# Kernel optimization log

Hardware: AMD Instinct MI355X
Metric: run time of the kernel (lower is better)

The kernel has to match this reference:

```python
import jax, jax.numpy as jnp
from jax import lax

D_MODEL = 1024
BATCH = 8
SEQ = 4096
DEPTH = 2

HEAD_DIM = 64
MIX_HEADS = D_MODEL // HEAD_DIM
A_HEADS = MIX_HEADS // 2
B_HEADS = MIX_HEADS - A_HEADS
C_HEADS = MIX_HEADS
C_KV_HEADS = max(1, C_HEADS // 8)
A_WIDTH = A_HEADS * HEAD_DIM
B_WIDTH = B_HEADS * HEAD_DIM
C_WIDTH = C_HEADS * HEAD_DIM
C_KV_WIDTH = C_KV_HEADS * HEAD_DIM
EVEN_IN = 4 * A_WIDTH + 4 * B_WIDTH
ODD_IN = 2 * C_WIDTH + 2 * C_KV_WIDTH
DILATED_PAIRS = ((128, 1), (512, 4), (2048, 16))
MOBA_BLOCK = 256
MOBA_TOPK = 3
MOBA_QCHUNK = 32
C_WINDOW = 128
BAND_BLOCK = 128
ROPE_THETA = 10000.0
NORM_EPS = 1e-6
NEG_INF = -1e30
N_EVEN = (DEPTH + 1) // 2
N_ODD = DEPTH // 2


def rms_norm(x, g):
    xf = x.astype(jnp.float32)
    xf = xf * lax.rsqrt(jnp.mean(xf * xf, axis=-1, keepdims=True) + NORM_EPS)
    return xf.astype(x.dtype) * g


def rope_tables(seq):
    pos = jnp.arange(seq, dtype=jnp.float32)
    inv_freq = ROPE_THETA ** (-jnp.arange(0, HEAD_DIM, 2, dtype=jnp.float32) / HEAD_DIM)
    ang = pos[:, None] * inv_freq[None, :]
    ang = jnp.concatenate([ang, ang], axis=-1)
    return jnp.cos(ang), jnp.sin(ang)


def apply_rope(t, cos, sin):
    tf = t.astype(jnp.float32)
    t1, t2 = jnp.split(tf, 2, axis=-1)
    rot = jnp.concatenate([-t2, t1], axis=-1)
    return (tf * cos + rot * sin).astype(t.dtype)


def qk_prep(t, g, cos, sin):
    return apply_rope(rms_norm(t, g), cos, sin)


def to_heads(t, n_heads):
    b, s, _ = t.shape
    return t.reshape(b, s, n_heads, HEAD_DIM).transpose(0, 2, 1, 3)


def from_heads(t):
    b, h, s, d = t.shape
    return t.transpose(0, 2, 1, 3).reshape(b, s, h * d)


def split_cols(t, widths):
    parts, start = [], 0
    for w in widths:
        parts.append(t[..., start:start + w])
        start += w
    return parts


def banded_attention(q, k, v, max_dist, sinks=None):
    n, hk, g, seq, d = q.shape
    nq = -(-seq // BAND_BLOCK)
    lp = nq * BAND_BLOCK
    qb = jnp.pad(q, ((0, 0), (0, 0), (0, 0), (0, lp - seq), (0, 0))).reshape(n, hk, g, nq, BAND_BLOCK, d)
    kv_pad = ((0, 0), (0, 0), (BAND_BLOCK, lp - seq), (0, 0))

    def windows(t):
        tb = jnp.pad(t, kv_pad).reshape(n, hk, nq + 1, BAND_BLOCK, d)
        return jnp.concatenate([tb[:, :, :-1], tb[:, :, 1:]], axis=3)

    kw, vw = windows(k), windows(v)
    s = jnp.einsum('nhgcqd,nhckd->nhgcqk', qb, kw, preferred_element_type=jnp.float32) * (d ** -0.5)
    blk = jnp.arange(nq)[:, None, None]
    qi = jnp.arange(BAND_BLOCK)[None, :, None]
    kj = jnp.arange(2 * BAND_BLOCK)[None, None, :]
    dist = BAND_BLOCK + qi - kj
    kpos = (blk - 1) * BAND_BLOCK + kj
    mask = (dist >= 0) & (dist <= max_dist) & (kpos >= 0)
    s = jnp.where(mask, s, NEG_INF)
    m = jnp.max(s, axis=-1)
    if sinks is not None:
        sk = sinks.astype(jnp.float32)[None, :, :, None, None]
        m = jnp.maximum(m, sk)
    p = jnp.exp(s - m[..., None])
    l = jnp.sum(p, axis=-1)
    if sinks is not None:
        l = l + jnp.exp(sk - m)
    o = jnp.einsum('nhgcqk,nhckd->nhgcqd', p, vw.astype(jnp.float32)) / l[..., None]
    lse = m + jnp.log(l)
    o = o.reshape(n, hk, g, lp, d)[:, :, :, :seq]
    lse = lse.reshape(n, hk, g, lp)[:, :, :, :seq]
    return o, lse


def dilated_mixture_attention(q, k, v):
    b, h, seq, d = q.shape
    outs, lses = [], []
    for window, dil in DILATED_PAIRS:
        sub = seq // dil

        def to_sub(t):
            return t.reshape(b, h, sub, dil, d).transpose(0, 3, 1, 2, 4).reshape(b * dil, h, sub, d)

        o, lse = banded_attention(to_sub(q)[:, :, None], to_sub(k), to_sub(v), window // dil)
        outs.append(o[:, :, 0].reshape(b, dil, h, sub, d).transpose(0, 2, 3, 1, 4).reshape(b, h, seq, d))
        lses.append(lse[:, :, 0].reshape(b, dil, h, sub).transpose(0, 2, 3, 1).reshape(b, h, seq))
    w = jax.nn.softmax(jnp.stack(lses, axis=0), axis=0)
    return jnp.sum(w[..., None] * jnp.stack(outs, axis=0), axis=0)


def moba_attention(q, k, v):
    b, h, seq, d = q.shape
    nb = -(-seq // MOBA_BLOCK)
    sp = nb * MOBA_BLOCK
    pad = ((0, 0), (0, 0), (0, sp - seq), (0, 0))
    qp, kp, vp = jnp.pad(q, pad), jnp.pad(k, pad), jnp.pad(v, pad)
    kb = kp.reshape(b, h, nb, MOBA_BLOCK, d)
    vb = vp.reshape(b, h, nb, MOBA_BLOCK, d)
    scale = d ** -0.5
    own_blk = jnp.arange(sp) // MOBA_BLOCK
    n_sel = min(MOBA_TOPK, nb - 1)
    nc = sp // MOBA_QCHUNK

    def to_chunks(t):
        return jnp.moveaxis(t.reshape(b, h, nc, MOBA_QCHUNK, t.shape[-1]), 2, 0)

    xs = [jnp.arange(nc), to_chunks(qp)]
    if n_sel > 0:
        kmean = jnp.mean(kb.astype(jnp.float32), axis=3)
        gate = jnp.einsum('bhsd,bhnd->bhsn', qp.astype(jnp.float32), kmean)
        past = jnp.arange(nb)[None, :] < own_blk[:, None]
        gate = jnp.where(past, gate, NEG_INF)
        _, sel = lax.top_k(gate, n_sel)
        sel_valid = sel < own_blk[:, None]
        xs += [to_chunks(sel), to_chunks(sel_valid)]
    bi = jnp.arange(b)[:, None, None]
    hi = jnp.arange(h)[None, :, None]
    offs = jnp.arange(MOBA_BLOCK)

    def one_chunk(args):
        c, qc = args[0], args[1]
        qpos = c * MOBA_QCHUNK + jnp.arange(MOBA_QCHUNK)
        blk = (c * MOBA_QCHUNK) // MOBA_BLOCK
        k_own = lax.dynamic_slice_in_dim(kp, blk * MOBA_BLOCK, MOBA_BLOCK, axis=2)
        v_own = lax.dynamic_slice_in_dim(vp, blk * MOBA_BLOCK, MOBA_BLOCK, axis=2)
        s_own = jnp.einsum('bhqd,bhkd->bhqk', qc, k_own, preferred_element_type=jnp.float32) * scale
        causal = (blk * MOBA_BLOCK + offs)[None, :] <= qpos[:, None]
        s_own = jnp.where(causal, s_own, NEG_INF)
        if n_sel == 0:
            p = jax.nn.softmax(s_own, axis=-1)
            return jnp.einsum('bhqk,bhkd->bhqd', p, v_own.astype(jnp.float32))
        selc, validc = args[2], args[3]
        flat = selc.reshape(b, h, MOBA_QCHUNK * n_sel)
        k_sel = kb[bi, hi, flat].reshape(b, h, MOBA_QCHUNK, n_sel * MOBA_BLOCK, d)
        v_sel = vb[bi, hi, flat].reshape(b, h, MOBA_QCHUNK, n_sel * MOBA_BLOCK, d)
        s_sel = jnp.einsum('bhqd,bhqkd->bhqk', qc, k_sel, preferred_element_type=jnp.float32) * scale
        s_sel = jnp.where(jnp.repeat(validc, MOBA_BLOCK, axis=-1), s_sel, NEG_INF)
        p = jax.nn.softmax(jnp.concatenate([s_sel, s_own], axis=-1), axis=-1)
        nsk = n_sel * MOBA_BLOCK
        return (jnp.einsum('bhqk,bhqkd->bhqd', p[..., :nsk], v_sel.astype(jnp.float32))
                + jnp.einsum('bhqk,bhkd->bhqd', p[..., nsk:], v_own.astype(jnp.float32)))

    out = lax.map(one_chunk, tuple(xs))
    return jnp.moveaxis(out, 0, 2).reshape(b, h, sp, d)[:, :, :seq]


def sliding_window_sink_attention(q, k, v, sinks):
    b, hq, seq, d = q.shape
    g = hq // C_KV_HEADS
    o, _ = banded_attention(q.reshape(b, C_KV_HEADS, g, seq, d), k, v, C_WINDOW - 1,
                            sinks.reshape(C_KV_HEADS, g))
    return o.reshape(b, hq, seq, d)


def even_layer(x, g_norm, w_in, w_out, qn_a, kn_a, qn_b, kn_b, cos, sin):
    h = rms_norm(x, g_norm)
    proj = h @ w_in
    qa, ka, va, za, qb, kb, vb, zb = split_cols(proj, [A_WIDTH] * 4 + [B_WIDTH] * 4)
    qa = qk_prep(to_heads(qa, A_HEADS), qn_a, cos, sin)
    ka = qk_prep(to_heads(ka, A_HEADS), kn_a, cos, sin)
    qb = qk_prep(to_heads(qb, B_HEADS), qn_b, cos, sin)
    kb = qk_prep(to_heads(kb, B_HEADS), kn_b, cos, sin)
    oa = dilated_mixture_attention(qa, ka, to_heads(va, A_HEADS))
    ob = moba_attention(qb, kb, to_heads(vb, B_HEADS))
    y = from_heads(jnp.concatenate([oa, ob], axis=1)).astype(x.dtype)
    z = jnp.concatenate([za, zb], axis=-1)
    return x + (y * jax.nn.silu(z)) @ w_out


def odd_layer(x, g_norm, w_in, w_out, qn_c, kn_c, sinks, cos, sin):
    h = rms_norm(x, g_norm)
    proj = h @ w_in
    qc, kc, vc, zc = split_cols(proj, [C_WIDTH, C_KV_WIDTH, C_KV_WIDTH, C_WIDTH])
    qc = qk_prep(to_heads(qc, C_HEADS), qn_c, cos, sin)
    kc = qk_prep(to_heads(kc, C_KV_HEADS), kn_c, cos, sin)
    oc = sliding_window_sink_attention(qc, kc, to_heads(vc, C_KV_HEADS), sinks)
    y = from_heads(oc).astype(x.dtype)
    return x + (y * jax.nn.silu(zc)) @ w_out


def setup_inputs(seed: int = 0) -> dict:
    key = jax.random.key(seed)
    ks = jax.random.split(key, 16)

    def normal(k, shape, scale):
        return jax.random.normal(k, shape, jnp.float32) * scale

    def gain(k, shape):
        return 1.0 + 0.05 * jax.random.normal(k, shape, jnp.float32)

    return {
        'x': normal(ks[0], (BATCH, SEQ, D_MODEL), 1.0),
        'norm_even': gain(ks[1], (N_EVEN, D_MODEL)),
        'w_in_even': normal(ks[2], (N_EVEN, D_MODEL, EVEN_IN), D_MODEL ** -0.5),
        'w_out_even': normal(ks[3], (N_EVEN, A_WIDTH + B_WIDTH, D_MODEL), (A_WIDTH + B_WIDTH) ** -0.5),
        'qnorm_a': gain(ks[4], (N_EVEN, HEAD_DIM)),
        'knorm_a': gain(ks[5], (N_EVEN, HEAD_DIM)),
        'qnorm_b': gain(ks[6], (N_EVEN, HEAD_DIM)),
        'knorm_b': gain(ks[7], (N_EVEN, HEAD_DIM)),
        'norm_odd': gain(ks[8], (N_ODD, D_MODEL)),
        'w_in_odd': normal(ks[9], (N_ODD, D_MODEL, ODD_IN), D_MODEL ** -0.5),
        'w_out_odd': normal(ks[10], (N_ODD, C_WIDTH, D_MODEL), C_WIDTH ** -0.5),
        'qnorm_c': gain(ks[11], (N_ODD, HEAD_DIM)),
        'knorm_c': gain(ks[12], (N_ODD, HEAD_DIM)),
        'sinks_c': normal(ks[13], (N_ODD, C_HEADS), 1.0),
    }


def reference(x, norm_even, w_in_even, w_out_even, qnorm_a, knorm_a, qnorm_b, knorm_b,
              norm_odd, w_in_odd, w_out_odd, qnorm_c, knorm_c, sinks_c):
    cos, sin = rope_tables(x.shape[1])
    for layer in range(DEPTH):
        i = layer // 2
        if layer % 2 == 0:
            x = even_layer(x, norm_even[i], w_in_even[i], w_out_even[i],
                           qnorm_a[i], knorm_a[i], qnorm_b[i], knorm_b[i], cos, sin)
        else:
            x = odd_layer(x, norm_odd[i], w_in_odd[i], w_out_odd[i],
                          qnorm_c[i], knorm_c[i], sinks_c[i], cos, sin)
    return x
```

## Files before the change

### kernel.hip

```cpp
#include <hip/hip_runtime.h>
#include <hip/hip_cooperative_groups.h>
#include <cstdio>
#include <cstdint>
namespace cg = cooperative_groups;
namespace pg8 {
#define PG8_LAS __attribute__((address_space(3)))
typedef unsigned short bf16_t;
typedef short bf16x8 __attribute__((ext_vector_type(8)));
typedef float f32x4 __attribute__((ext_vector_type(4)));
typedef unsigned u32x4 __attribute__((ext_vector_type(4)));
constexpr int BM = 256, BK = 64, HALF = 128, HTB = HALF * BK * 2  , STAGE_BYTES = 8 * HTB, NXCD = 8, WGM = 8;

__host__ __device__ __forceinline__ int lds_byte(int r, int c) { const int st = (r >> 4) * 2 + (c >> 5), rr = r & 15, cc = c & 31, ob = rr * 64 + cc * 2; return st * 1024 + (ob ^ (((ob >> 9) & 1) << 5)); }
__host__ __device__ __forceinline__ void stage_rc(int b, int& R, int& C) { const int st = b / 1024, sb = b % 1024, swz = sb ^ (((sb >> 9) & 1) << 5); R = (st >> 1) * 16 + swz / 64; C = (st & 1) * 32 + (swz % 64) / 2; }
__host__ __device__ __forceinline__ int perm32(int rho) { const int n = rho >> 4, i = rho & 15; return 8 * (i >> 2) + 4 * n + (i & 3); }

struct Unit { int pm, pn; };
struct Gemm { const bf16_t* A; const bf16_t* Bt; int M, N, K; };

struct StaticOrder {
    int nM, nN, nwg, G, c;
    __host__ __device__ void init(int M, int N, int G_, int c_) { nM = M / BM; nN = N / BM; nwg = nM * nN; G = G_; c = c_; }
    __host__ __device__ bool next(int i, Unit& u) const {
        const long L = (long)i * G + c; if (L >= nwg) return false;
// ... 97 lines not shown
        }
        if constexpr (ALIGN_EPI) { if (wr == 0) PG8_BAR; }
        if constexpr (!Epi::AFTER_DRAIN) { E(acc, cur, wr, wc, fr, fq); S.done(cur); }
        if (!has_next) break;
#pragma unroll
        for (int a = 0; a < 2; ++a)
#pragma unroll
            for (int b = 0; b < 2; ++b)
#pragma unroll
                for (int m = 0; m < 4; ++m)
#pragma unroll
                    for (int n = 0; n < 2; ++n) acc[a][b][m][n] = (f32x4){0.f, 0.f, 0.f, 0.f};
        cur = nxt; cA = nA; cB = nB; ++ui;
        if constexpr (ALIGN_EPI) { if (wr == 1) PG8_BAR; }
    }
    PG8_WAIT_V(0);
    if constexpr (!ALIGN_EPI) { if (wr == 0) PG8_BAR; }
    PG8_BAR;
    if constexpr (Epi::AFTER_DRAIN) { E.fused(acc, cur, wr, wc, fr, fq, lds, wid, lane); S.done(cur); }
#undef PG8_SA
#undef PG8_SB
#undef PG8_STAGE
#undef PG8_LDA
#undef PG8_LDB
#undef PG8_MMA
#undef PG8_WAIT_V
#undef PG8_WAIT_L
#undef PG8_BAR
#undef PG8_SCHED
}
}

using pg8::bf16_t; using pg8::bf16x8; using pg8::f32x4; using pg8::u32x4; using pg8::Unit;
typedef float f32x16 __attribute__((ext_vector_type(16)));
typedef short s16x4 __attribute__((ext_vector_type(4)));
typedef unsigned u32x2 __attribute__((ext_vector_type(2)));
typedef float f32x2 __attribute__((ext_vector_type(2)));
#define DI __device__ __forceinline__
#define LAS __attribute__((address_space(3)))

constexpr int BATCH = 8, SEQ = 4096, DM = 1024, NTOK = BATCH * SEQ;
constexpr int N_IN0 = 4096, N_IN1 = 2304;
constexpr float NORM_EPS = 1e-6f;
constexpr float SC_LOG2 = 0.125f * 1.44269504088896341f;
constexpr float NEGBIG = -1e30f;
constexpr int NTHREADS = 512;
#ifndef PH_MASK
#define PH_MASK 0x7f
#endif
#ifndef PROBE_REP
#define PROBE_REP 0
#endif
#define NREP(k) (((PROBE_REP >> (k)) & 1) ? 2 : 1)
constexpr int LDS_BYTES = 131072 + 8192;

constexpr size_t MiB = 1u << 20;
constexpr size_t WS_BT0 = 0 * MiB, WS_BT1 = 8 * MiB, WS_BT2 = 10 * MiB, WS_BT3 = 15 * MiB;
constexpr size_t WS_BAR = 17 * MiB + 512 * 1024;
constexpr size_t WS_GAINS = 17 * MiB;
constexpr size_t WS_RSTD0 = 18 * MiB, WS_CS = 19 * MiB, WS_KMP = 20 * MiB, WS_SSQ = 21 * MiB;
constexpr size_t WS_XB = 32 * MiB;
constexpr size_t WS_Y = 32 * MiB;
constexpr size_t WS_QA = 96 * MiB, WS_KA = 128 * MiB, WS_VTA = 160 * MiB, WS_QB = 192 * MiB, WS_KB = 224 * MiB, WS_VTB = 256 * MiB;
constexpr size_t WS_ZS = 288 * MiB;
constexpr size_t WS_X1 = 352 * MiB;
constexpr size_t WS_X1B = 96 * MiB;
constexpr size_t WS_QC = 160 * MiB, WS_KC = 224 * MiB, WS_VTC = 232 * MiB, WS_ZS1 = 240 * MiB;
constexpr size_t WS_EXO = 352 * MiB, WS_EXL = 416 * MiB;
constexpr size_t WS_END = 480 * MiB;

struct Params {
    const float* x; const float* norm_even; const float* w_in_even; const float* w_out_even;
    const float* qn_a; const float* kn_a; const float* qn_b; const float* kn_b;
    const float* norm_odd; const float* w_in_odd; const float* w_out_odd; const float* qn_c; const float* kn_c; const float* sinks;
    float* out; unsigned char* ws;
};

typedef __bf16 bf16v2 __attribute__((ext_vector_type(2)));
DI unsigned cvt_pk(float lo, float hi) { const f32x2 v = {lo, hi}; return __builtin_bit_cast(unsigned, __builtin_convertvector(v, bf16v2)); }
DI float bf_lo(unsigned u) { return __uint_as_float(u << 16); }
DI float bf_hi(unsigned u) { return __uint_as_float(u & 0xffff0000u); }

DI void p0_weight_tile(LAS float* tile, const float* W, bf16_t* Bt, int N, const float* g, bool permute, int t) {
    const int tid = threadIdx.x;
    const int ntn = N / 64, k0 = (t / ntn) * 64, n0 = (t % ntn) * 64;
    {
        const int n = tid & 63, kr = tid >> 6;
#pragma unroll
        for (int i = 0; i < 8; ++i) { const int k = kr + 8 * i; tile[k * 65 + n] = W[(size_t)(k0 + k) * N + n0 + n] * (g ? g[k0 + k] : 1.0f); }
    }
    __syncthreads();
    {
        const int nn = tid >> 3, ks = tid & 7;
        const int nlog = n0 + nn;
        const int c = permute ? ((nlog & ~255) | (((nlog >> 5) & 1) << 7) | (((nlog >> 6) & 3) << 5) | (nlog & 31)) : nlog;
        float v[8];
#pragma unroll
        for (int i = 0; i < 8; ++i) v[i] = tile[(ks * 8 + i) * 65 + nn];
        u32x4 w; w.x = cvt_pk(v[0], v[1]); w.y = cvt_pk(v[2], v[3]); w.z = cvt_pk(v[4], v[5]); w.w = cvt_pk(v[6], v[7]);
        *(u32x4*)(Bt + (size_t)c * 1024 + k0 + ks * 8) = w;
    }
    __syncthreads();
}

DI void sincos_d(double x, double& s, double& c) {
    const double kq = __builtin_rint(x * 0.63661977236758134308);
    double r = __builtin_fma(-kq, 1.57079632679489655800e+00, x); r = __builtin_fma(-kq, 6.12323399573676603587e-17, r);
// ... 172 lines not shown
};

struct EpiOut {
    static constexpr bool PERM = true, AFTER_DRAIN = false;
    const float* resid; float* out; bf16_t* xb; float* ssq;
    __device__ __forceinline__ void operator()(const f32x4 (&acc)[2][2][4][2], const Unit& u, int wr, int wc, int fr, int fq) const {
        const int col0 = u.pn * 256 + wc * 32 + 8 * fq, rowbase = u.pm * 256 + wr * 64 + fr;
#pragma unroll
        for (int ai = 0; ai < 2; ++ai)
#pragma unroll
            for (int m = 0; m < 4; ++m) {
                const int row = rowbase + ai * 128 + m * 16; const size_t off = (size_t)row * DM + col0;
                float q = 0.f;
#pragma unroll
                for (int bj = 0; bj < 2; ++bj) {
                    const f32x4 r0 = *(const f32x4*)(resid + off + bj * 128), r1 = *(const f32x4*)(resid + off + bj * 128 + 4);
                    const f32x4 o0 = r0 + acc[ai][bj][m][0], o1 = r1 + acc[ai][bj][m][1];
                    *(f32x4*)(out + off + bj * 128) = o0; *(f32x4*)(out + off + bj * 128 + 4) = o1;
                    if (xb) {
                        u32x4 w; w.x = cvt_pk(o0[0], o0[1]); w.y = cvt_pk(o0[2], o0[3]); w.z = cvt_pk(o1[0], o1[1]); w.w = cvt_pk(o1[2], o1[3]);
                        *(u32x4*)(xb + off + bj * 128) = w;
                        q += (o0[0] * o0[0] + o0[1] * o0[1]) + (o0[2] * o0[2] + o0[3] * o0[3]) + (o1[0] * o1[0] + o1[1] * o1[1]) + (o1[2] * o1[2] + o1[3] * o1[3]);
                    }
                }
                if (xb) { q += __shfl_xor(q, 16); q += __shfl_xor(q, 32); if (fq == 0) ssq[(size_t)row * 16 + u.pn * 4 + wc] = q; }
            }
    }
};

#define MFMA32(a, b, c) __builtin_amdgcn_mfma_f32_32x32x16_bf16((a), (b), (c), 0, 0, 0)
constexpr int TROW = 144;
constexpr int TBUF = 2 * 32 * TROW;
struct TileRegs { u32x4 k[4]; u32x4 v[4]; };
struct ASt { f32x16 o0, o1; float l; };
struct QT { bf16x8 qf[4]; ASt st; };

DI void qt_init(QT& t, const bf16_t* qrow, int h) {
    const bf16x8* qp = (const bf16x8*)qrow;
#pragma unroll
    for (int ks = 0; ks < 4; ++ks) t.qf[ks] = qp[2 * ks + h];
#pragma unroll
    for (int i = 0; i < 16; ++i) { t.st.o0[i] = 0.f; t.st.o1[i] = 0.f; }
    t.st.l = 0.f;
}

DI void tile_gload(TileRegs& t, const bf16_t* K, const bf16_t* V, int kbase, int kstride, int lane) {
    const int row0 = lane >> 3, ch = lane & 7;
#pragma unroll
    for (int i = 0; i < 4; ++i) {
        const unsigned off = (unsigned)((kbase + kstride * (row0 + 8 * i)) * 128 + ch * 16);
        t.k[i] = *(const u32x4*)((const unsigned char*)K + off); t.v[i] = *(const u32x4*)((const unsigned char*)V + off);
    }
}
DI void tile_lds_write(LAS unsigned char* buf, const TileRegs& t, int lane) {
    const int row0 = lane >> 3, ch = lane & 7;
#pragma unroll
    for (int i = 0; i < 4; ++i) {
        const int off = (row0 + 8 * i) * TROW + ch * 16;
        *(LAS u32x4*)(buf + off) = t.k[i]; *(LAS u32x4*)(buf + 32 * TROW + off) = t.v[i];
    }
}
DI void load_kfrag(bf16x8 (&kf)[4], LAS unsigned char* buf, int lane) {
    const int r = lane & 31, h = lane >> 5;
#pragma unroll
    for (int ks = 0; ks < 4; ++ks) kf[ks] = *(const LAS bf16x8*)(buf + r * TROW + (2 * ks + h) * 16);
}
DI void load_vfrag(bf16x8 (&vf)[2][2], LAS unsigned char* buf, int lane) {
    const int h = lane >> 5, q = (lane & 15) >> 2, p = lane & 3, blk = (lane >> 4) & 1;
    LAS unsigned char* vb = buf + 32 * TROW + (4 * h + q) * TROW + 32 * blk + 8 * p;
#pragma unroll
    for (int dt = 0; dt < 2; ++dt)
#pragma unroll
        for (int s2 = 0; s2 < 2; ++s2) {
            const s16x4 lo = __builtin_amdgcn_ds_read_tr16_b64_v4i16((LAS s16x4*)(vb + (16 * s2) * TROW + 64 * dt));
            const s16x4 hi4 = __builtin_amdgcn_ds_read_tr16_b64_v4i16((LAS s16x4*)(vb + (16 * s2 + 8) * TROW + 64 * dt));
            vf[dt][s2] = __builtin_shufflevector(lo, hi4, 0, 1, 2, 3, 4, 5, 6, 7);
        }
}
DI void qk_mfma(f32x16& s, const bf16x8 (&kf)[4], const bf16x8 (&qf)[4]) {
#pragma unroll
    for (int i = 0; i < 16; ++i) s[i] = 0.f;
#pragma unroll
    for (int ks = 0; ks < 4; ++ks) s = MFMA32(kf[ks], qf[ks], s);
}
DI void softmax_p(ASt& st, f32x16& s, int dist0, int kstride, int hi, bool lane_ok, bool elem) {
    if (elem) {
        int d0 = dist0; asm volatile("" : "+v"(d0));
#pragma unroll
        for (int i = 0; i < 16; ++i) {
            const unsigned dist = (unsigned)(d0 - kstride * ((i & 3) + 8 * (i >> 2)));
            s[i] = (dist <= (unsigned)hi) ? s[i] : NEGBIG;
        }
    }
    float ps0 = 0.f, ps1 = 0.f;
#pragma unroll
    for (int i = 0; i < 16; i += 2) { s[i] = __builtin_amdgcn_exp2f(s[i]); s[i + 1] = __builtin_amdgcn_exp2f(s[i + 1]); ps0 += s[i]; ps1 += s[i + 1]; }
    st.l += lane_ok ? (ps0 + ps1) : 0.f;
}
DI void pv_mfma(ASt& st, const f32x16& s, const bf16x8 (&vf)[2][2]) {
#pragma unroll
    for (int s2 = 0; s2 < 2; ++s2) {
        u32x4 p;
        p.x = cvt_pk(s[8 * s2 + 0], s[8 * s2 + 1]); p.y = cvt_pk(s[8 * s2 + 2], s[8 * s2 + 3]);
        p.z = cvt_pk(s[8 * s2 + 4], s[8 * s2 + 5]); p.w = cvt_pk(s[8 * s2 + 6], s[8 * s2 + 7]);
        const bf16x8 pb = __builtin_bit_cast(bf16x8, p);
        st.o0 = MFMA32(vf[0][s2], pb, st.o0);
        st.o1 = MFMA32(vf[1][s2], pb, st.o1);
    }
}
DI void pack_p(bf16x8 (&pb)[2], const f32x16& s, bool lane_ok) {
    const unsigned lm = lane_ok ? 0xffffffffu : 0u;
#pragma unroll
    for (int s2 = 0; s2 < 2; ++s2) {
        u32x4 p;
        p.x = cvt_pk(s[8 * s2 + 0], s[8 * s2 + 1]) & lm; p.y = cvt_pk(s[8 * s2 + 2], s[8 * s2 + 3]) & lm;
        p.z = cvt_pk(s[8 * s2 + 4], s[8 * s2 + 5]) & lm; p.w = cvt_pk(s[8 * s2 + 6], s[8 * s2 + 7]) & lm;
        pb[s2] = __builtin_bit_cast(bf16x8, p);
    }
}
DI bf16x8 load_vfrag1(LAS unsigned char* vb, int dt, int s2) {
    const s16x4 lo = __builtin_amdgcn_ds_read_tr16_b64_v4i16((LAS s16x4*)(vb + (16 * s2) * TROW + 64 * dt));
    const s16x4 hi4 = __builtin_amdgcn_ds_read_tr16_b64_v4i16((LAS s16x4*)(vb + (16 * s2 + 8) * TROW + 64 * dt));
    return __builtin_shufflevector(lo, hi4, 0, 1, 2, 3, 4, 5, 6, 7);
}
DI void core2(QT& a, QT& b, LAS unsigned char* buf, int dist0a, int dist0b, int kstride, int hi, bool elem, bool oka, bool okb, float m0, int lane) {
    const int r = lane & 31, h = lane >> 5;
    f32x16 sa, sb;
    {
        const float c = -m0;
        const f32x16 cinit = {c, c, c, c, c, c, c, c, c, c, c, c, c, c, c, c};
        const bf16x8 kf = *(const LAS bf16x8*)(buf + r * TROW + h * 16); sa = MFMA32(kf, a.qf[0], cinit); sb = MFMA32(kf, b.qf[0], cinit);
    }
#pragma unroll
    for (int ks = 1; ks < 4; ++ks) { const bf16x8 kf = *(const LAS bf16x8*)(buf + r * TROW + (2 * ks + h) * 16); sa = MFMA32(kf, a.qf[ks], sa); sb = MFMA32(kf, b.qf[ks], sb); }
    LAS unsigned char* vb = buf + 32 * TROW + (4 * h + ((lane & 15) >> 2)) * TROW + 32 * ((lane >> 4) & 1) + 8 * (lane & 3);
    softmax_p(a.st, sa, dist0a, kstride, hi, oka, elem);
    {
        bf16x8 pa[2]; pack_p(pa, sa, oka);
#pragma unroll
        for (int s2 = 0; s2 < 2; ++s2) {
            const bf16x8 v0 = load_vfrag1(vb, 0, s2), v1 = load_vfrag1(vb, 1, s2);
            a.st.o0 = MFMA32(v0, pa[s2], a.st.o0); a.st.o1 = MFMA32(v1, pa[s2], a.st.o1);
        }
    }
    softmax_p(b.st, sb, dist0b, kstride, hi, okb, elem);
    {
        bf16x8 pb[2]; pack_p(pb, sb, okb);
#pragma unroll
        for (int s2 = 0; s2 < 2; ++s2) {
            const bf16x8 v0 = load_vfrag1(vb, 0, s2), v1 = load_vfrag1(vb, 1, s2);
            b.st.o0 = MFMA32(v0, pb[s2], b.st.o0); b.st.o1 = MFMA32(v1, pb[s2], b.st.o1);
        }
    }
}
DI bool band_all_ok(int dist0, int kstride, int hi, int h) {
    const int d_first = dist0 + kstride * 4 * h, d_last = d_first - 31 * kstride;
    return (d_last >= 0) && (d_first <= hi);
}
DI void band2(QT& a, QT& b, LAS unsigned char* buf, int dist0a, int dist0b, int kstride, int hi, int who, float m0, int lane) {
    const bool oka = who != 1, okb = who != 0;
    const bool allok = (!oka || band_all_ok(dist0a, kstride, hi, lane >> 5)) && (!okb || band_all_ok(dist0b, kstride, hi, lane >> 5));
    const bool elem = __builtin_amdgcn_ballot_w64(!allok) != 0ull;
    core2(a, b, buf, dist0a, dist0b, kstride, hi, elem, oka, okb, m0, lane);
}

DI void attn_finish(ASt& st, float sink_l2, float m0, const bf16_t* zs, bf16_t* y, size_t rowoff  , int h) {
    float l = st.l + __shfl_xor(st.l, 32);
    l += (sink_l2 > -1e29f) ? __builtin_amdgcn_exp2f(sink_l2 - m0) : 0.f;
    const float inv = 1.0f / l;
#pragma unroll
    for (int dt = 0; dt < 2; ++dt)
#pragma unroll
        for (int g = 0; g < 4; ++g) {
            const size_t off = rowoff + 32 * dt + 8 * g + 4 * h;
            const u32x2 z = *(const u32x2*)(zs + off);
            const float v0 = (dt ? st.o1[4 * g + 0] : st.o0[4 * g + 0]) * inv * bf_lo(z.x);
            const float v1 = (dt ? st.o1[4 * g + 1] : st.o0[4 * g + 1]) * inv * bf_hi(z.x);
            const float v2 = (dt ? st.o1[4 * g + 2] : st.o0[4 * g + 2]) * inv * bf_lo(z.y);
            const float v3 = (dt ? st.o1[4 * g + 3] : st.o0[4 * g + 3]) * inv * bf_hi(z.y);
            u32x2 w; w.x = cvt_pk(v0, v1); w.y = cvt_pk(v2, v3);
            *(u32x2*)(y + off) = w;
        }
}

DI void attn_a_y(unsigned char* ws, LAS unsigned char* buf, int bh, int t0, int lane) {
    const int r = lane & 31, h = lane >> 5;
    const bf16_t* Q = (const bf16_t*)(ws + WS_QA) + (size_t)bh * SEQ * 64;
    const bf16_t* K = (const bf16_t*)(ws + WS_KA) + (size_t)bh * SEQ * 64;
    const bf16_t* V = (const bf16_t*)(ws + WS_VTA) + (size_t)bh * SEQ * 64;
    const int qpa = t0 + r, qpb = qpa + 32;
    const float m0 = ((const float*)(ws + WS_GAINS))[400];
    QT a, b; qt_init(a, Q + (size_t)qpa * 64, h); qt_init(b, Q + (size_t)qpb * 64, h);
    TileRegs tr;
    int T = (t0 >= 128) ? 0 : (128 - t0) / 32;
    tile_gload(tr, K, V, t0 - 128 + 32 * T, 1, lane);
    for (;;) {
        tile_lds_write(buf, tr, lane);
        const bool have = (T + 1) < 6;
        if (have) tile_gload(tr, K, V, t0 - 128 + 32 * (T + 1), 1, lane);
        const int kb = t0 - 128 + 32 * T;
        band2(a, b, buf, qpa - kb - 4 * h, qpb - kb - 4 * h, 1, 128, 2, m0, lane);
        if (!have) break;
        ++T;
    }
    const float la = a.st.l + __shfl_xor(a.st.l, 32), lb = b.st.l + __shfl_xor(b.st.l, 32);
// ... 27 lines not shown
        const float* exb = exa + 8 * 64;
#pragma unroll
        for (int g = 0; g < 4; ++g) {
            const f32x4 a0 = *(const f32x4*)(exa + 8 * g), a1 = *(const f32x4*)(exa + 32 + 8 * g), b0 = *(const f32x4*)(exb + 8 * g), b1 = *(const f32x4*)(exb + 32 + 8 * g);
#pragma unroll
            for (int j = 0; j < 4; ++j) { a.st.o0[4 * g + j] = a0[j]; a.st.o1[4 * g + j] = a1[j]; b.st.o0[4 * g + j] = b0[j]; b.st.o1[4 * g + j] = b1[j]; }
        }
        const float* exl = (const float*)(ws + WS_EXL) + (size_t)bh * SEQ;
        a.st.l = (h == 0) ? exl[qpa] : 0.f; b.st.l = (h == 0) ? exl[qpb] : 0.f;
    }
    TileRegs tr;
    int tc = a_next(-1, ra, i0);
    { int kb, ks, hi, who; (void)a_tile_desc(tc, ra, i0, kb, ks, hi, who); tile_gload(tr, K, V, kb, ks, lane); }
    for (;;) {
        tile_lds_write(buf, tr, lane);
        const int tn = a_next(tc, ra, i0);
        if (tn < 18) { int kb, ks, hi, who; (void)a_tile_desc(tn, ra, i0, kb, ks, hi, who); tile_gload(tr, K, V, kb, ks, lane); }
        {
            int kb, ks, hi, who; (void)a_tile_desc(tc, ra, i0, kb, ks, hi, who);
            const int d0a = qpa - kb - ks * 4 * h, d0b = qpb - kb - ks * 4 * h;
            band2(a, b, buf, d0a, d0b, ks, hi, who, m0, lane);
        }
        if (tn >= 18) break;
        tc = tn;
    }
    const int bb = bh >> 3, head = bh & 7;
    attn_finish(a.st, NEGBIG, m0, (const bf16_t*)(ws + WS_ZS), (bf16_t*)(ws + WS_Y), ((size_t)bb * SEQ + qpa) * DM + head * 64, h);
    attn_finish(b.st, NEGBIG, m0, (const bf16_t*)(ws + WS_ZS), (bf16_t*)(ws + WS_Y), ((size_t)bb * SEQ + qpb) * DM + head * 64, h);
}

DI unsigned moba_select(const bf16x8 (&qf)[4], LAS float* km, int qblk, int h) {
    float v1 = -3e38f, v2 = -3e38f, v3 = -3e38f; int i1 = 31, i2 = 31, i3 = 31;
    for (int n = 0; n < qblk; ++n) {
        float g = 0.f;
#pragma unroll
        for (int ks = 0; ks < 4; ++ks) {
            const LAS f32x4* kp = (const LAS f32x4*)(km + n * 64 + 16 * ks + 8 * h);
            const f32x4 x = kp[0], y = kp[1];
            const u32x4 qu = __builtin_bit_cast(u32x4, qf[ks]);
            g += bf_lo(qu.x) * x[0] + bf_hi(qu.x) * x[1] + bf_lo(qu.y) * x[2] + bf_hi(qu.y) * x[3]
               + bf_lo(qu.z) * y[0] + bf_hi(qu.z) * y[1] + bf_lo(qu.w) * y[2] + bf_hi(qu.w) * y[3];
        }
        g += __shfl_xor(g, 32);
        if (g > v1) { v3 = v2; i3 = i2; v2 = v1; i2 = i1; v1 = g; i1 = n; }
        else if (g > v2) { v3 = v2; i3 = i2; v2 = g; i2 = n; }
        else if (g > v3) { v3 = g; i3 = n; }
    }
    unsigned sel = 0u;
    if (i1 < 16) sel |= 1u << i1;
    if (i2 < 16) sel |= 1u << i2;
    if (i3 < 16) sel |= 1u << i3;
    return sel;
}
DI void attn_b_item(unsigned char* ws, LAS unsigned char* buf, LAS float* km  , int bh, int qblk, int w4, int lane) {
    const int r = lane & 31, h = lane >> 5;
    const bf16_t* Q = (const bf16_t*)(ws + WS_QB) + (size_t)bh * SEQ * 64;
    const bf16_t* K = (const bf16_t*)(ws + WS_KB) + (size_t)bh * SEQ * 64;
    const bf16_t* V = (const bf16_t*)(ws + WS_VTB) + (size_t)bh * SEQ * 64;
    const int qpa = qblk * 256 + w4 * 64 + r, qpb = qpa + 32;
    const float m0 = ((const float*)(ws + WS_GAINS))[401];
    QT a, b; qt_init(a, Q + (size_t)qpa * 64, h); qt_init(b, Q + (size_t)qpb * 64, h);
    const unsigned sela = moba_select(a.qf, km, qblk, h), selb = moba_select(b.qf, km, qblk, h);
    unsigned uni = 0u;
    for (int n = 0; n < qblk; ++n) { if (__builtin_amdgcn_ballot_w64(((sela | selb) >> n) & 1u) != 0ull) uni |= 1u << n; }
    uni |= 1u << qblk;
    const int own_tiles = 2 * w4 + 2;
    TileRegs tr;
#define B_ADV(n_, T_, ok_) do { const int cnt_ = ((n_) == qblk) ? own_tiles : 8; if (++(T_) >= cnt_) { const unsigned rest_ = uni & ~((2u << (n_)) - 1u); if (rest_) { (n_) = __builtin_ctz(rest_); (T_) = 0; } else (ok_) = false; } } while (0)
    int nc = __builtin_ctz(uni), Tc = 0; bool okc = true;
    tile_gload(tr, K, V, nc * 256, 1, lane);
    for (;;) {
        tile_lds_write(buf, tr, lane);
        int nl = nc, Tl = Tc; bool okl = true; B_ADV(nl, Tl, okl);
        if (okl) tile_gload(tr, K, V, nl * 256 + 32 * Tl, 1, lane);
        {
            const int kb = nc * 256 + 32 * Tc;
            const bool own = (nc == qblk);
            const bool oka = own ? (Tc <= 2 * w4) : (((sela >> nc) & 1u) != 0u), okb = own ? true : (((selb >> nc) & 1u) != 0u);
            core2(a, b, buf, qpa - kb - 4 * h, qpb - kb - 4 * h, 1, 0x7fffffff, own && (Tc >= 2 * w4), oka, okb, m0, lane);
        }
        if (!okl) break;
        nc = nl; Tc = Tl;
    }
#undef B_ADV
    const int bb = bh >> 3, head = 8 + (bh & 7);
    attn_finish(a.st, NEGBIG, m0, (const bf16_t*)(ws + WS_ZS), (bf16_t*)(ws + WS_Y), ((size_t)bb * SEQ + qpa) * DM + head * 64, h);
    attn_finish(b.st, NEGBIG, m0, (const bf16_t*)(ws + WS_ZS), (bf16_t*)(ws + WS_Y), ((size_t)bb * SEQ + qpb) * DM + head * 64, h);
}

DI void attn_c_item(unsigned char* ws, LAS unsigned char* buf, int b, int hq, int chunk, int wid, int lane) {
    const int r = lane & 31, h = lane >> 5, kvh = hq >> 3;
    const bf16_t* Qa = (const bf16_t*)(ws + WS_QC) + ((size_t)b * 16 + hq) * SEQ * 64;
    const bf16_t* K = (const bf16_t*)(ws + WS_KC) + ((size_t)b * 2 + kvh) * SEQ * 64;
    const bf16_t* V = (const bf16_t*)(ws + WS_VTC) + ((size_t)b * 2 + kvh) * SEQ * 64;
    const int t0 = chunk * 256 + wid * 32, qpos = t0 + r;
    const float m0 = ((const float*)(ws + WS_GAINS))[402];
    QT qa, qb; qt_init(qa, Qa + (size_t)qpos * 64, h); qt_init(qb, Qa + (size_t)SEQ * 64 + (size_t)qpos * 64, h);
    TileRegs tr;
    int T = (t0 >= 128) ? 0 : (128 - t0) / 32;
    tile_gload(tr, K, V, t0 - 128 + 32 * T, 1, lane);
    for (;;) {
        tile_lds_write(buf, tr, lane);
        const bool have = (T + 1) < 5;
        if (have) tile_gload(tr, K, V, t0 - 128 + 32 * (T + 1), 1, lane);
        const int d0 = qpos - (t0 - 128 + 32 * T) - 4 * h;
        band2(qa, qb, buf, d0, d0, 1, 127, 2, m0, lane);
        if (!have) break;
        ++T;
    }
    const float* sinks = (const float*)(ws + WS_GAINS) + 384;
    const size_t rowoff = ((size_t)b * SEQ + qpos) * DM + hq * 64;
    attn_finish(qa.st, sinks[hq] * 1.44269504088896341f, m0, (const bf16_t*)(ws + WS_ZS1), (bf16_t*)(ws + WS_Y), rowoff, h);
    attn_finish(qb.st, sinks[hq + 1] * 1.44269504088896341f, m0, (const bf16_t*)(ws + WS_ZS1), (bf16_t*)(ws + WS_Y), rowoff + 64, h);
}

#define XB_TMO      128
#define XB_XCNT(j)  (256  + 64 * (j))
#define XB_XSUB(j)  (1280 + 64 * (j))
#define XB_XGEN(j)  (2304 + 64 * (j))
#define XB_TOP      3328
#define XB_TOPGEN   3392
#define XCD_BAR_WORDS 3456
#define XB_SPIN_CAP (1u << 18)

__device__ __forceinline__ unsigned xb_ld(unsigned* p)              { return __hip_atomic_load(p, __ATOMIC_RELAXED, __HIP_MEMORY_SCOPE_AGENT); }
__device__ __forceinline__ unsigned xb_add(unsigned* p, unsigned v) { return __hip_atomic_fetch_add(p, v, __ATOMIC_RELAXED, __HIP_MEMORY_SCOPE_AGENT); }
__device__ __forceinline__ unsigned xb_xcc_id() { return (unsigned)__builtin_amdgcn_s_getreg((3 << 11) | 20) & 0xFu; }
#define XB_SPIN(cond, bar) do { unsigned _sp = 0; while (cond) { __builtin_amdgcn_s_sleep(1); \
    if ((++_sp & 255u) == 0u) { if (xb_ld(&(bar)[XB_TMO])) break; if (_sp > XB_SPIN_CAP) { atomicAdd(&(bar)[XB_TMO], 1u); break; } } } } while (0)

struct XcdBarrier {
    unsigned* bar; unsigned x;
    volatile LAS unsigned* st;
};

__device__ __forceinline__ XcdBarrier xcd_barrier_post(unsigned* bar, volatile LAS unsigned* st) {
    XcdBarrier b; b.bar = bar; b.x = xb_xcc_id(); b.st = st;
// ... 36 lines not shown
            asm volatile("s_waitcnt vmcnt(0)" ::: "memory");
        } else {
            XB_SPIN(xb_ld(&bar[XB_XGEN(b.x)]) == gen, bar);
            __builtin_amdgcn_fence(__ATOMIC_ACQUIRE, "agent");
            asm volatile("s_waitcnt vmcnt(0)" ::: "memory");
        }
    }
    __syncthreads();
}


__global__ void __launch_bounds__(NTHREADS) fwd_megakernel(Params P) {
    extern __shared__ __attribute__((aligned(16))) unsigned char lds_raw[];
    cg::grid_group grid = cg::this_grid();
    LAS unsigned char* lds = (LAS unsigned char*)lds_raw;
    unsigned char* ws = P.ws;
    const int G = gridDim.x, bid = blockIdx.x;
    volatile LAS unsigned* xb_st = (volatile LAS unsigned*)(lds + LDS_BYTES - 16);
    if (threadIdx.x == 0) { xb_st[0] = 0u; xb_st[1] = 0u; }
    __syncthreads();
    const XcdBarrier xbar = xcd_barrier_post((unsigned*)(ws + WS_BAR), xb_st);
#define PHASE_IDS() int tid_l = threadIdx.x; asm volatile("" : "+v"(tid_l)); const int tid = tid_l, lane = tid & 63, wid = __builtin_amdgcn_readfirstlane(tid >> 6); (void)lane; (void)wid

    if constexpr (PH_MASK & 1) { for (int rep = 0; rep < NREP(0); ++rep) p0_prologue(P, lds); }
    if (G == 0x7fffffff) grid.sync();
    xcd_barrier(xbar);

    if constexpr ((PH_MASK & 2) != 0) {
        pg8::Gemm g{(const bf16_t*)(ws + WS_XB), (const bf16_t*)(ws + WS_BT0), NTOK, N_IN0, DM};
        pg8::StaticOrder S; S.init(NTOK, N_IN0, G, bid);
        EpiIn E{0, ws};
        for (int rep = 0; rep < NREP(1); ++rep) pg8::gemm_phase<EpiIn, pg8::StaticOrder, true, true>(lds, g, S, E);
    }
    xcd_barrier(xbar);

    if constexpr ((PH_MASK & 4) != 0) {
        PHASE_IDS();
        LAS float* km = (LAS float*)(lds + 8 * TBUF);
        LAS unsigned char* buf = lds + wid * TBUF;
        const float* kmp = (const float*)(ws + WS_KMP);
#define P2_DECODE(it_) const int itt = (it_) & 511, j = itt >> 8, c = itt & 255, xcd = c & 7, slot = c >> 3, idx = j * 32 + slot;   \
                       const int bh = xcd * 8 + (idx >> 3), sub = idx & 7; (void)j
#define P2_STAGE_KM(tab_, bh_) do { for (int e = tid; e < 1024; e += NTHREADS) km[(tab_) * 1024 + e] = kmp[(size_t)(bh_) * 1024 + e] + kmp[(size_t)(64 + (bh_)) * 1024 + e]; } while (0)
        for (int rep = 0; rep < 2; ++rep) {
            if (rep == 0 || NREP(2) == 2) {
                __syncthreads();
                { int k = 0; for (int it = bid; it < 512 && k < 2; it += G, ++k) { P2_DECODE(it); (void)sub; P2_STAGE_KM(k, bh); } }
                __syncthreads();
                int k = 0;
                for (int it = bid; it < 512; it += G, ++k) {
                    P2_DECODE(it);
                    if (k >= 2) { __syncthreads(); P2_STAGE_KM(k & 1, bh); __syncthreads(); }
                    const bool lo = (wid < 4) != ((k & 1) != 0);
                    attn_b_item(ws, buf, km + (k & 1) * 1024, bh, lo ? sub : 15 - sub, wid & 3, lane);
                }
            }
            if (rep == 0 || NREP(7) == 2) {
                for (int it = 512 + bid; it < 1024; it += G) {
                    P2_DECODE(it);
                    attn_a_y(ws, buf, bh, sub * 512 + wid * 64, lane);
                    __syncthreads();
                    attn_a_x(ws, buf, bh, wid, sub * 32, lane);
                }
            }
        }
#undef P2_DECODE
#undef P2_STAGE_KM
    }
    xcd_barrier(xbar);

    if constexpr ((PH_MASK & 8) != 0) {
        pg8::Gemm g{(const bf16_t*)(ws + WS_Y), (const bf16_t*)(ws + WS_BT1), NTOK, DM, DM};
        pg8::StaticOrder S; S.init(NTOK, DM, G, bid);
        EpiOut E{P.x, (float*)(ws + WS_X1), (bf16_t*)(ws + WS_X1B), (float*)(ws + WS_SSQ)};
        for (int rep = 0; rep < NREP(3); ++rep) pg8::gemm_phase<EpiOut, pg8::StaticOrder, true, true>(lds, g, S, E);
    }
    xcd_barrier(xbar);

    if constexpr ((PH_MASK & 16) != 0) {
        pg8::Gemm g{(const bf16_t*)(ws + WS_X1B), (const bf16_t*)(ws + WS_BT2), NTOK, N_IN1, DM};
        pg8::StaticOrder S; S.init(NTOK, N_IN1, G, bid);
        EpiIn E{1, ws};
        for (int rep = 0; rep < NREP(4); ++rep) pg8::gemm_phase<EpiIn, pg8::StaticOrder, true, true>(lds, g, S, E);
    }
    xcd_barrier(xbar);

    if constexpr ((PH_MASK & 32) != 0) {
        PHASE_IDS();
        for (int rep = 0; rep < NREP(5); ++rep)
        for (int it = bid; it < 1024; it += G) {
            const int j = it >> 8, c = it & 255, xcd = c & 7, slot = c >> 3, idx = j * 32 + slot;
            const int bkv = xcd * 2 + (idx >> 6), rem = idx & 63, hq = (bkv & 1) * 8 + 2 * (rem >> 4), chunk = rem & 15;
            attn_c_item(ws, lds + wid * TBUF, bkv >> 1, hq, chunk, wid, lane);
        }
    }
    xcd_barrier(xbar);

    if constexpr ((PH_MASK & 64) != 0) {
        pg8::Gemm g{(const bf16_t*)(ws + WS_Y), (const bf16_t*)(ws + WS_BT3), NTOK, DM, DM};
        pg8::StaticOrder S; S.init(NTOK, DM, G, bid);
        EpiOut E{(const float*)(ws + WS_X1), P.out, nullptr, nullptr};
        for (int rep = 0; rep < NREP(6); ++rep) pg8::gemm_phase<EpiOut, pg8::StaticOrder, true, true>(lds, g, S, E);
    }
}

extern "C" void kernel_launch(void* const* d_in, const int* in_sizes, int n_in, void* d_out, int out_size, void* d_ws, size_t ws_size, hipStream_t stream) {
    static int grid_blocks = 0;
// ... 26 lines not shown
```

Measured before the change: 1.159 ms.

## Compact sparsely-selected MoBA blocks into gathered query tiles to skip wasted MFMA work

```diff
diff --git a/kernel.hip b/kernel.hip
--- a/kernel.hip
+++ b/kernel.hip
@@ -173,7 +173,7 @@
 #define PROBE_REP 0
 #endif
 #define NREP(k) (((PROBE_REP >> (k)) & 1) ? 2 : 1)
-constexpr int LDS_BYTES = 131072 + 8192;
+constexpr int LDS_BYTES = 157696;
 
 constexpr size_t MiB = 1u << 20;
 constexpr size_t WS_BT0 = 0 * MiB, WS_BT1 = 8 * MiB, WS_BT2 = 10 * MiB, WS_BT3 = 15 * MiB;
@@ -452,6 +452,7 @@
         t.k[i] = *(const u32x4*)((const unsigned char*)K + off); t.v[i] = *(const u32x4*)((const unsigned char*)V + off);
     }
 }
+DI bf16x8 lds_frag(const LAS unsigned char* p) { return __builtin_bit_cast(bf16x8, *(const LAS u32x4*)p); }
 DI void tile_lds_write(LAS unsigned char* buf, const TileRegs& t, int lane) {
     const int row0 = lane >> 3, ch = lane & 7;
 #pragma unroll
@@ -463,7 +464,7 @@
 DI void load_kfrag(bf16x8 (&kf)[4], LAS unsigned char* buf, int lane) {
     const int r = lane & 31, h = lane >> 5;
 #pragma unroll
-    for (int ks = 0; ks < 4; ++ks) kf[ks] = *(const LAS bf16x8*)(buf + r * TROW + (2 * ks + h) * 16);
+    for (int ks = 0; ks < 4; ++ks) kf[ks] = lds_frag(buf + r * TROW + (2 * ks + h) * 16);
 }
 DI void load_vfrag(bf16x8 (&vf)[2][2], LAS unsigned char* buf, int lane) {
     const int h = lane >> 5, q = (lane & 15) >> 2, p = lane & 3, blk = (lane >> 4) & 1;
@@ -483,7 +484,8 @@
 #pragma unroll
     for (int ks = 0; ks < 4; ++ks) s = MFMA32(kf[ks], qf[ks], s);
 }
-DI void softmax_p(ASt& st, f32x16& s, int dist0, int kstride, int hi, bool lane_ok, bool elem) {
+template <bool SUB>
+DI void softmax_p(ASt& st, f32x16& s, int dist0, int kstride, int hi, bool lane_ok, bool elem, float sub) {
     if (elem) {
         int d0 = dist0; asm volatile("" : "+v"(d0));
 #pragma unroll
@@ -494,7 +496,9 @@
     }
     float ps0 = 0.f, ps1 = 0.f;
 #pragma unroll
-    for (int i = 0; i < 16; i += 2) { s[i] = __builtin_amdgcn_exp2f(s[i]); s[i + 1] = __builtin_amdgcn_exp2f(s[i + 1]); ps0 += s[i]; ps1 += s[i + 1]; }
+    for (int i = 0; i < 16; i += 2) {
+        s[i] = __builtin_amdgcn_exp2f(SUB ? s[i] - sub : s[i]); s[i + 1] = __builtin_amdgcn_exp2f(SUB ? s[i + 1] - sub : s[i + 1]); ps0 += s[i]; ps1 += s[i + 1];
+    }
     st.l += lane_ok ? (ps0 + ps1) : 0.f;
 }
 DI void pv_mfma(ASt& st, const f32x16& s, const bf16x8 (&vf)[2][2]) {
@@ -529,12 +533,12 @@
     {
         const float c = -m0;
         const f32x16 cinit = {c, c, c, c, c, c, c, c, c, c, c, c, c, c, c, c};
-        const bf16x8 kf = *(const LAS bf16x8*)(buf + r * TROW + h * 16); sa = MFMA32(kf, a.qf[0], cinit); sb = MFMA32(kf, b.qf[0], cinit);
-    }
-#pragma unroll
-    for (int ks = 1; ks < 4; ++ks) { const bf16x8 kf = *(const LAS bf16x8*)(buf + r * TROW + (2 * ks + h) * 16); sa = MFMA32(kf, a.qf[ks], sa); sb = MFMA32(kf, b.qf[ks], sb); }
+        const bf16x8 kf = lds_frag(buf + r * TROW + h * 16); sa = MFMA32(kf, a.qf[0], cinit); sb = MFMA32(kf, b.qf[0], cinit);
+    }
+#pragma unroll
+    for (int ks = 1; ks < 4; ++ks) { const bf16x8 kf = lds_frag(buf + r * TROW + (2 * ks + h) * 16); sa = MFMA32(kf, a.qf[ks], sa); sb = MFMA32(kf, b.qf[ks], sb); }
     LAS unsigned char* vb = buf + 32 * TROW + (4 * h + ((lane & 15) >> 2)) * TROW + 32 * ((lane >> 4) & 1) + 8 * (lane & 3);
-    softmax_p(a.st, sa, dist0a, kstride, hi, oka, elem);
+    softmax_p<false>(a.st, sa, dist0a, kstride, hi, oka, elem, 0.f);
     {
         bf16x8 pa[2]; pack_p(pa, sa, oka);
 #pragma unroll
@@ -543,7 +547,7 @@
             a.st.o0 = MFMA32(v0, pa[s2], a.st.o0); a.st.o1 = MFMA32(v1, pa[s2], a.st.o1);
         }
     }
-    softmax_p(b.st, sb, dist0b, kstride, hi, okb, elem);
+    softmax_p<false>(b.st, sb, dist0b, kstride, hi, okb, elem, 0.f);
     {
         bf16x8 pb[2]; pack_p(pb, sb, okb);
 #pragma unroll
@@ -551,6 +555,24 @@
             const bf16x8 v0 = load_vfrag1(vb, 0, s2), v1 = load_vfrag1(vb, 1, s2);
             b.st.o0 = MFMA32(v0, pb[s2], b.st.o0); b.st.o1 = MFMA32(v1, pb[s2], b.st.o1);
         }
+    }
+}
+DI void core1g(ASt& st, const bf16x8 (&qf)[4], LAS unsigned char* buf, bool ok, float m0, int lane) {
+    const int r = lane & 31, h = lane >> 5;
+    f32x16 s;
+    {
+        const f32x16 zero = {0.f, 0.f, 0.f, 0.f, 0.f, 0.f, 0.f, 0.f, 0.f, 0.f, 0.f, 0.f, 0.f, 0.f, 0.f, 0.f};
+        const bf16x8 kf = lds_frag(buf + r * TROW + h * 16); s = MFMA32(kf, qf[0], zero);
+    }
+#pragma unroll
+    for (int ks = 1; ks < 4; ++ks) { const bf16x8 kf = lds_frag(buf + r * TROW + (2 * ks + h) * 16); s = MFMA32(kf, qf[ks], s); }
+    LAS unsigned char* vb = buf + 32 * TROW + (4 * h + ((lane & 15) >> 2)) * TROW + 32 * ((lane >> 4) & 1) + 8 * (lane & 3);
+    softmax_p<true>(st, s, 0, 0, 0, ok, false, m0);
+    bf16x8 p[2]; pack_p(p, s, ok);
+#pragma unroll
+    for (int s2 = 0; s2 < 2; ++s2) {
+        const bf16x8 v0 = load_vfrag1(vb, 0, s2), v1 = load_vfrag1(vb, 1, s2);
+        st.o0 = MFMA32(v0, p[s2], st.o0); st.o1 = MFMA32(v1, p[s2], st.o1);
     }
 }
 DI bool band_all_ok(int dist0, int kstride, int hi, int h) {
@@ -684,7 +706,7 @@
     if (i3 < 16) sel |= 1u << i3;
     return sel;
 }
-DI void attn_b_item(unsigned char* ws, LAS unsigned char* buf, LAS float* km  , int bh, int qblk, int w4, int lane) {
+DI void attn_b_item(unsigned char* ws, LAS unsigned char* buf, LAS unsigned char* qbuf, LAS unsigned* tbl, LAS float* km  , int bh, int qblk, int w4, int lane) {
     const int r = lane & 31, h = lane >> 5;
     const bf16_t* Q = (const bf16_t*)(ws + WS_QB) + (size_t)bh * SEQ * 64;
     const bf16_t* K = (const bf16_t*)(ws + WS_KB) + (size_t)bh * SEQ * 64;
@@ -692,29 +714,92 @@
     const int qpa = qblk * 256 + w4 * 64 + r, qpb = qpa + 32;
     const float m0 = ((const float*)(ws + WS_GAINS))[401];
     QT a, b; qt_init(a, Q + (size_t)qpa * 64, h); qt_init(b, Q + (size_t)qpb * 64, h);
+    TileRegs tr;
+    tile_gload(tr, Q, Q + 32 * 64, qblk * 256 + w4 * 64, 1, lane); tile_lds_write(qbuf, tr, lane);
     const unsigned sela = moba_select(a.qf, km, qblk, h), selb = moba_select(b.qf, km, qblk, h);
-    unsigned uni = 0u;
-    for (int n = 0; n < qblk; ++n) { if (__builtin_amdgcn_ballot_w64(((sela | selb) >> n) & 1u) != 0ull) uni |= 1u << n; }
-    uni |= 1u << qblk;
+    unsigned uni = 0u, cmask = 0u;
+    for (int n = 0; n < qblk; ++n) {
+        const unsigned mA = (unsigned)__builtin_amdgcn_ballot_w64(((sela >> n) & 1u) != 0u), mB = (unsigned)__builtin_amdgcn_ballot_w64(((selb >> n) & 1u) != 0u);
+        const int tot = __builtin_popcount(mA) + __builtin_popcount(mB);
+        if (tot > 0) { uni |= 1u << n; if (tot <= 32) cmask |= 1u << n; }
+    }
+    uni = (uni & ~cmask) | (1u << qblk);
     const int own_tiles = 2 * w4 + 2;
-    TileRegs tr;
+    {
 #define B_ADV(n_, T_, ok_) do { const int cnt_ = ((n_) == qblk) ? own_tiles : 8; if (++(T_) >= cnt_) { const unsigned rest_ = uni & ~((2u << (n_)) - 1u); if (rest_) { (n_) = __builtin_ctz(rest_); (T_) = 0; } else (ok_) = false; } } while (0)
-    int nc = __builtin_ctz(uni), Tc = 0; bool okc = true;
-    tile_gload(tr, K, V, nc * 256, 1, lane);
-    for (;;) {
-        tile_lds_write(buf, tr, lane);
-        int nl = nc, Tl = Tc; bool okl = true; B_ADV(nl, Tl, okl);
-        if (okl) tile_gload(tr, K, V, nl * 256 + 32 * Tl, 1, lane);
-        {
-            const int kb = nc * 256 + 32 * Tc;
-            const bool own = (nc == qblk);
-            const bool oka = own ? (Tc <= 2 * w4) : (((sela >> nc) & 1u) != 0u), okb = own ? true : (((selb >> nc) & 1u) != 0u);
-            core2(a, b, buf, qpa - kb - 4 * h, qpb - kb - 4 * h, 1, 0x7fffffff, own && (Tc >= 2 * w4), oka, okb, m0, lane);
-        }
-        if (!okl) break;
-        nc = nl; Tc = Tl;
-    }
+        int nc = __builtin_ctz(uni), Tc = 0;
+        tile_gload(tr, K, V, nc * 256, 1, lane);
+        for (;;) {
+            tile_lds_write(buf, tr, lane);
+            int nl = nc, Tl = Tc; bool okl = true; B_ADV(nl, Tl, okl);
+            if (okl) tile_gload(tr, K, V, nl * 256 + 32 * Tl, 1, lane);
+            {
+                const int kb = nc * 256 + 32 * Tc;
+                const bool own = (nc == qblk);
+                const bool oka = own ? (Tc <= 2 * w4) : (((sela >> nc) & 1u) != 0u), okb = own ? true : (((selb >> nc) & 1u) != 0u);
+                core2(a, b, buf, qpa - kb - 4 * h, qpb - kb - 4 * h, 1, 0x7fffffff, own && (Tc >= 2 * w4), oka, okb, m0, lane);
+            }
+            if (!okl) break;
+            nc = nl; Tc = Tl;
+        }
 #undef B_ADV
+    }
+    if (cmask) {
+        int n = __builtin_ctz(cmask);
+        tile_gload(tr, K, V, n * 256, 1, lane);
+        for (;;) {
+            const unsigned rest = cmask & ~((2u << n) - 1u);
+            const int nn = rest ? __builtin_ctz(rest) : -1;
+            const bool selA = ((sela >> n) & 1u) != 0u, selB = ((selb >> n) & 1u) != 0u;
+            const unsigned mA = (unsigned)__builtin_amdgcn_ballot_w64(selA), mB = (unsigned)__builtin_amdgcn_ballot_w64(selB);
+            const int cntA = __builtin_popcount(mA), tot = cntA + __builtin_popcount(mB);
+            const unsigned below = (1u << r) - 1u;
+            const int posA = __builtin_popcount(mA & below), posB = cntA + __builtin_popcount(mB & below);
+            if (h == 0) { if (selA) tbl[posA] = (unsigned)r; if (selB) tbl[posB] = (unsigned)(32 + r); }
+            const bool okg = r < tot;
+            const unsigned src = okg ? tbl[r] : 0u;
+            bf16x8 gq[4]; ASt g;
+            {
+#pragma unroll
+                for (int ks = 0; ks < 4; ++ks) gq[ks] = lds_frag(qbuf + src * TROW + (2 * ks + h) * 16);
+#pragma unroll
+                for (int i = 0; i < 16; ++i) { g.o0[i] = 0.f; g.o1[i] = 0.f; }
+                g.l = 0.f;
+            }
+#pragma unroll 1
+            for (int T = 0; T < 8; ++T) {
+                tile_lds_write(buf, tr, lane);
+                if (T < 7) tile_gload(tr, K, V, n * 256 + 32 * (T + 1), 1, lane);
+                else if (nn >= 0) tile_gload(tr, K, V, nn * 256, 1, lane);
+                core1g(g, gq, buf, okg, m0, lane);
+            }
+            {
+#pragma unroll
+                for (int g4 = 0; g4 < 4; ++g4) {
+                    *(LAS u32x4*)(buf + lane * TROW + 16 * g4) = __builtin_bit_cast(u32x4, (f32x4){g.o0[4 * g4], g.o0[4 * g4 + 1], g.o0[4 * g4 + 2], g.o0[4 * g4 + 3]});
+                    *(LAS u32x4*)(buf + lane * TROW + 64 + 16 * g4) = __builtin_bit_cast(u32x4, (f32x4){g.o1[4 * g4], g.o1[4 * g4 + 1], g.o1[4 * g4 + 2], g.o1[4 * g4 + 3]});
+                }
+                *(LAS u32x4*)(buf + lane * TROW + 128) = __builtin_bit_cast(u32x4, (f32x4){g.l, 0.f, 0.f, 0.f});
+                const LAS unsigned char* ra_ = buf + ((selA ? posA : 0) + 32 * h) * TROW;
+                const LAS unsigned char* rb_ = buf + ((selB ? posB : 0) + 32 * h) * TROW;
+                const float fa = selA ? 1.0f : 0.f, fb = selB ? 1.0f : 0.f;
+#pragma unroll
+                for (int g4 = 0; g4 < 4; ++g4) {
+                    const f32x4 x0 = __builtin_bit_cast(f32x4, *(const LAS u32x4*)(ra_ + 16 * g4)), x1 = __builtin_bit_cast(f32x4, *(const LAS u32x4*)(ra_ + 64 + 16 * g4));
+                    const f32x4 y0 = __builtin_bit_cast(f32x4, *(const LAS u32x4*)(rb_ + 16 * g4)), y1 = __builtin_bit_cast(f32x4, *(const LAS u32x4*)(rb_ + 64 + 16 * g4));
+#pragma unroll
+                    for (int j = 0; j < 4; ++j) {
+                        a.st.o0[4 * g4 + j] += fa * x0[j]; a.st.o1[4 * g4 + j] += fa * x1[j];
+                        b.st.o0[4 * g4 + j] += fb * y0[j]; b.st.o1[4 * g4 + j] += fb * y1[j];
+                    }
+                }
+                const f32x4 xl = __builtin_bit_cast(f32x4, *(const LAS u32x4*)(ra_ + 128)), yl = __builtin_bit_cast(f32x4, *(const LAS u32x4*)(rb_ + 128));
+                a.st.l += fa * xl[0]; b.st.l += fb * yl[0];
+            }
+            if (nn < 0) break;
+            n = nn;
+        }
+    }
     const int bb = bh >> 3, head = 8 + (bh & 7);
     attn_finish(a.st, NEGBIG, m0, (const bf16_t*)(ws + WS_ZS), (bf16_t*)(ws + WS_Y), ((size_t)bb * SEQ + qpa) * DM + head * 64, h);
     attn_finish(b.st, NEGBIG, m0, (const bf16_t*)(ws + WS_ZS), (bf16_t*)(ws + WS_Y), ((size_t)bb * SEQ + qpb) * DM + head * 64, h);
@@ -857,7 +942,7 @@
                     P2_DECODE(it);
                     if (k >= 2) { __syncthreads(); P2_STAGE_KM(k & 1, bh); __syncthreads(); }
                     const bool lo = (wid < 4) != ((k & 1) != 0);
-                    attn_b_item(ws, buf, km + (k & 1) * 1024, bh, lo ? sub : 15 - sub, wid & 3, lane);
+                    attn_b_item(ws, buf, lds + 82944 + wid * TBUF, (LAS unsigned*)(lds + 81920 + wid * 128), km + (k & 1) * 1024, bh, lo ? sub : 15 - sub, wid & 3, lane);
                 }
             }
             if (rep == 0 || NREP(7) == 2) {
```

Measured after the change: 1.144 ms. Within noise of the previous version (-1.3%).
